# Optimization experiments

Hardware: AMD Instinct MI355X
Metric: run time of the kernel (lower is better)

The kernel has to match this reference:

```python
import jax, jax.numpy as jnp
from jax import lax

D_MODEL = 1024
BATCH = 4
SEQ = 4096
DEPTH = 4
DEC_BATCH = 128
DEC_SEQ = 8
PAST_LEN = 8192

N_MIXERS = 3
N_ATTN = (DEPTH + 2) // 3
N_RGLRU = (DEPTH + 1) // 3
N_SCONV = DEPTH // 3

HEAD_DIM = 64
N_HEADS = D_MODEL // HEAD_DIM
N_KV_HEADS = max(1, N_HEADS // 8)
GQA_GROUP = N_HEADS // N_KV_HEADS
Q_DIM = N_HEADS * HEAD_DIM
KV_DIM = N_KV_HEADS * HEAD_DIM
WINDOW = 128
ROPE_THETA = 10000.0
NEG_INF = -1e30

D_RNN = D_MODEL
RG_BLOCKS = 4
RG_BLOCK_W = D_RNN // RG_BLOCKS
RG_CONV_W = 4
RG_C = 8.0

D_SCONV = D_MODEL
SCONV_W = 3

D_FF = -(-8 * D_MODEL // (3 * 256)) * 256

EPS = 1e-6


def rmsnorm(x, g):
    xf = x.astype(jnp.float32)
    y = xf * lax.rsqrt(jnp.mean(xf * xf, axis=-1, keepdims=True) + EPS)
    return (y * g.astype(jnp.float32)).astype(x.dtype)


def rope(x, pos):
    half = HEAD_DIM // 2
    inv = ROPE_THETA ** (-jnp.arange(half, dtype=jnp.float32) / half)
    ang = pos.astype(jnp.float32)[:, None] * inv[None, :]
    cos = jnp.cos(ang)[None, :, None, :]
    sin = jnp.sin(ang)[None, :, None, :]
    xf = x.astype(jnp.float32)
    x1, x2 = xf[..., :half], xf[..., half:]
    out = jnp.concatenate([x1 * cos - x2 * sin, x2 * cos + x1 * sin], axis=-1)
    return out.astype(x.dtype)


def swa_project(h, w_qkv, b_qkv, pos):
    B, T, _ = h.shape
    qkv = h @ w_qkv + b_qkv
    q = qkv[..., :Q_DIM].reshape(B, T, N_HEADS, HEAD_DIM)
    k = qkv[..., Q_DIM:Q_DIM + KV_DIM].reshape(B, T, N_KV_HEADS, HEAD_DIM)
    v = qkv[..., Q_DIM + KV_DIM:].reshape(B, T, N_KV_HEADS, HEAD_DIM)
    q = rope(q, pos).reshape(B, T, N_KV_HEADS, GQA_GROUP, HEAD_DIM)
    k = rope(k, pos)
    return q, k, v


def attn_core(q, k, v, mask, sinks):
    s = jnp.einsum('...qkgd,...skd->...kgqs', q.astype(jnp.float32), k.astype(jnp.float32)) * (HEAD_DIM ** -0.5)
    s = jnp.where(mask, s, NEG_INF)
    sink = jnp.broadcast_to(sinks.astype(jnp.float32).reshape(N_KV_HEADS, GQA_GROUP, 1, 1), s.shape[:-1] + (1,))
    p = jax.nn.softmax(jnp.concatenate([s, sink], axis=-1), axis=-1)[..., :-1]
    return jnp.einsum('...kgqs,...skd->...qkgd', p.astype(v.dtype), v)


def swa_prompt(h, w_qkv, b_qkv, w_o, b_o, sinks):
    B, T, _ = h.shape
    pos = jnp.arange(T, dtype=jnp.int32)
    q, k, v = swa_project(h, w_qkv, b_qkv, pos)
    nb = T // WINDOW
    qb = q.reshape(B, nb, WINDOW, N_KV_HEADS, GQA_GROUP, HEAD_DIM)
    kb = k.reshape(B, nb, WINDOW, N_KV_HEADS, HEAD_DIM)
    vb = v.reshape(B, nb, WINDOW, N_KV_HEADS, HEAD_DIM)
    kk = jnp.concatenate([jnp.concatenate([jnp.zeros_like(kb[:, :1]), kb[:, :-1]], axis=1), kb], axis=2)
    vv = jnp.concatenate([jnp.concatenate([jnp.zeros_like(vb[:, :1]), vb[:, :-1]], axis=1), vb], axis=2)
    i = jnp.arange(WINDOW)[:, None]
    c = jnp.arange(2 * WINDOW)[None, :]
    diff = i + WINDOW - c
    blk = jnp.arange(nb)[:, None, None]
    mask = (diff >= 0) & (diff < WINDOW) & (blk * WINDOW + c - WINDOW >= 0)
    o = attn_core(qb, kk, vv, mask[:, None, None], sinks)
    out = o.reshape(B, T, Q_DIM) @ w_o + b_o
    return out, k[:, T - WINDOW:], v[:, T - WINDOW:]


def swa_sample(h, ck, cv, w_qkv, b_qkv, w_o, b_o, sinks):
    B, T, _ = h.shape
    pos = PAST_LEN + jnp.arange(T, dtype=jnp.int32)
    q, k, v = swa_project(h, w_qkv, b_qkv, pos)
    kk = jnp.concatenate([ck.astype(k.dtype), k], axis=1)
    vv = jnp.concatenate([cv.astype(v.dtype), v], axis=1)
    i = jnp.arange(T)[:, None]
    c = jnp.arange(WINDOW + T)[None, :]
    diff = i + WINDOW - c
    mask = (diff >= 0) & (diff < WINDOW)
    o = attn_core(q, kk, vv, mask, sinks)
    out = o.reshape(B, T, Q_DIM) @ w_o + b_o
    return out, kk[:, T:], vv[:, T:]


def causal_dwconv(u, buf, w):
    T = u.shape[1]
    kw = w.shape[0]
    ext = jnp.concatenate([buf.astype(u.dtype), u], axis=1)
    y = ext[:, 0:T] * w[0]
    for j in range(1, kw):
        y = y + ext[:, j:j + T] * w[j]
    return y, ext[:, -(kw - 1):]


def linear_recurrence(a, b, h0):
    def combine(left, right):
        a1, b1 = left
        a2, b2 = right
        return a1 * a2, a2 * b1 + b2
    a_cum, b_cum = lax.associative_scan(combine, (a, b), axis=1)
    return a_cum * h0[:, None] + b_cum


def rglru_mixer(h, h0, conv_buf, w_gate, w_in, conv_w, conv_b, wa, ba, wx, bx, lam, w_out):
    B, T, _ = h.shape
    gate = jax.nn.gelu(h @ w_gate)
    u, new_buf = causal_dwconv(h @ w_in, conv_buf, conv_w)
    u = u + conv_b
    ub = u.reshape(B, T, RG_BLOCKS, RG_BLOCK_W)
    r = jax.nn.sigmoid(jnp.einsum('btnd,nde->btne', ub, wa).reshape(B, T, D_RNN) + ba)
    ig = jax.nn.sigmoid(jnp.einsum('btnd,nde->btne', ub, wx).reshape(B, T, D_RNN) + bx)
    log_a = RG_C * r.astype(jnp.float32) * jax.nn.log_sigmoid(lam.astype(jnp.float32))
    a = jnp.exp(log_a)
    mult = jnp.sqrt(-jnp.expm1(2.0 * log_a))
    hs = linear_recurrence(a, mult * (ig * u).astype(jnp.float32), h0.astype(jnp.float32))
    y = (hs.astype(h.dtype) * gate) @ w_out
    return y, hs[:, -1].astype(h0.dtype), new_buf


def sconv_mixer(h, buf, w_in, conv_w, w_out):
    bcx = h @ w_in
    bg = bcx[..., :D_SCONV]
    cg = bcx[..., D_SCONV:2 * D_SCONV]
    xv = bcx[..., 2 * D_SCONV:]
    y, new_buf = causal_dwconv(cg * xv, buf, conv_w)
    return (bg * y) @ w_out, new_buf


def swiglu(h, wg, wu, wd):
    return (jax.nn.silu(h @ wg) * (h @ wu)) @ wd


def setup_inputs(seed: int = 0) -> dict:
    key = jax.random.key(seed)
    keys = iter(jax.random.split(key, 64))

    def nrm(shape, scale):
        return scale * jax.random.normal(next(keys), shape, jnp.float32)

    x_prompt = nrm((BATCH, SEQ, D_MODEL), 1.0)
    x_sample = nrm((DEC_BATCH, DEC_SEQ, D_MODEL), 1.0)
    cache_k = nrm((N_ATTN, DEC_BATCH, WINDOW, N_KV_HEADS, HEAD_DIM), 1.0)
    cache_v = nrm((N_ATTN, DEC_BATCH, WINDOW, N_KV_HEADS, HEAD_DIM), 1.0)
    state_rglru_h = nrm((N_RGLRU, DEC_BATCH, D_RNN), 0.5)
    state_rglru_conv = nrm((N_RGLRU, DEC_BATCH, RG_CONV_W - 1, D_RNN), 1.0)
    state_shortconv = nrm((N_SCONV, DEC_BATCH, SCONV_W - 1, D_SCONV), 1.0)
    norm_mixer = 1.0 + nrm((DEPTH, D_MODEL), 0.02)
    norm_ffn = 1.0 + nrm((DEPTH, D_MODEL), 0.02)
    norm_final = 1.0 + nrm((D_MODEL,), 0.02)
    attn_w_qkv = nrm((N_ATTN, D_MODEL, Q_DIM + 2 * KV_DIM), D_MODEL ** -0.5)
    attn_b_qkv = nrm((N_ATTN, Q_DIM + 2 * KV_DIM), 0.02)
    attn_w_o = nrm((N_ATTN, Q_DIM, D_MODEL), Q_DIM ** -0.5)
    attn_b_o = nrm((N_ATTN, D_MODEL), 0.02)
    attn_sinks = nrm((N_ATTN, N_HEADS), 0.5)
    rglru_w_gate = nrm((N_RGLRU, D_MODEL, D_RNN), D_MODEL ** -0.5)
    rglru_w_in = nrm((N_RGLRU, D_MODEL, D_RNN), D_MODEL ** -0.5)
    rglru_conv_w = nrm((N_RGLRU, RG_CONV_W, D_RNN), RG_CONV_W ** -0.5)
    rglru_conv_b = nrm((N_RGLRU, D_RNN), 0.02)
    rglru_wa = nrm((N_RGLRU, RG_BLOCKS, RG_BLOCK_W, RG_BLOCK_W), RG_BLOCK_W ** -0.5)
    rglru_ba = nrm((N_RGLRU, D_RNN), 0.02)
    rglru_wx = nrm((N_RGLRU, RG_BLOCKS, RG_BLOCK_W, RG_BLOCK_W), RG_BLOCK_W ** -0.5)
    rglru_bx = nrm((N_RGLRU, D_RNN), 0.02)
    a_c = jax.random.uniform(next(keys), (N_RGLRU, D_RNN), jnp.float32, 0.9, 0.999)
    sig = a_c ** (1.0 / RG_C)
    rglru_lambda = jnp.log(sig) - jnp.log1p(-sig)
    rglru_w_out = nrm((N_RGLRU, D_RNN, D_MODEL), D_RNN ** -0.5)
    sconv_w_in = nrm((N_SCONV, D_MODEL, 3 * D_SCONV), D_MODEL ** -0.5)
    sconv_conv_w = nrm((N_SCONV, SCONV_W, D_SCONV), SCONV_W ** -0.5)
    sconv_w_out = nrm((N_SCONV, D_SCONV, D_MODEL), D_SCONV ** -0.5)
    ffn_w_gate = nrm((DEPTH, D_MODEL, D_FF), D_MODEL ** -0.5)
    ffn_w_up = nrm((DEPTH, D_MODEL, D_FF), D_MODEL ** -0.5)
    ffn_w_down = nrm((DEPTH, D_FF, D_MODEL), D_FF ** -0.5)
    return {
        "x_prompt": x_prompt, "x_sample": x_sample,
        "cache_k": cache_k, "cache_v": cache_v,
        "state_rglru_h": state_rglru_h, "state_rglru_conv": state_rglru_conv,
        "state_shortconv": state_shortconv,
        "norm_mixer": norm_mixer, "norm_ffn": norm_ffn, "norm_final": norm_final,
        "attn_w_qkv": attn_w_qkv, "attn_b_qkv": attn_b_qkv, "attn_w_o": attn_w_o,
        "attn_b_o": attn_b_o, "attn_sinks": attn_sinks,
        "rglru_w_gate": rglru_w_gate, "rglru_w_in": rglru_w_in, "rglru_conv_w": rglru_conv_w,
        "rglru_conv_b": rglru_conv_b, "rglru_wa": rglru_wa, "rglru_ba": rglru_ba,
        "rglru_wx": rglru_wx, "rglru_bx": rglru_bx, "rglru_lambda": rglru_lambda,
        "rglru_w_out": rglru_w_out,
        "sconv_w_in": sconv_w_in, "sconv_conv_w": sconv_conv_w, "sconv_w_out": sconv_w_out,
        "ffn_w_gate": ffn_w_gate, "ffn_w_up": ffn_w_up, "ffn_w_down": ffn_w_down,
    }


def reference(x_prompt, x_sample, cache_k, cache_v, state_rglru_h, state_rglru_conv, state_shortconv,
              norm_mixer, norm_ffn, norm_final,
              attn_w_qkv, attn_b_qkv, attn_w_o, attn_b_o, attn_sinks,
              rglru_w_gate, rglru_w_in, rglru_conv_w, rglru_conv_b, rglru_wa, rglru_ba,
              rglru_wx, rglru_bx, rglru_lambda, rglru_w_out,
              sconv_w_in, sconv_conv_w, sconv_w_out,
              ffn_w_gate, ffn_w_up, ffn_w_down):
    xp, xs = x_prompt, x_sample
    Bp = xp.shape[0]
    kp_l, vp_l, ks_l, vs_l = [], [], [], []
    hp_l, hs_l, rcp_l, rcs_l = [], [], [], []
    scp_l, scs_l = [], []
    for i in range(DEPTH):
        kind = i % N_MIXERS
        j = i // N_MIXERS
        hp = rmsnorm(xp, norm_mixer[i])
        hs = rmsnorm(xs, norm_mixer[i])
        if kind == 0:
            mp, kp, vp = swa_prompt(hp, attn_w_qkv[j], attn_b_qkv[j], attn_w_o[j], attn_b_o[j], attn_sinks[j])
            ms, ks, vs = swa_sample(hs, cache_k[j], cache_v[j], attn_w_qkv[j], attn_b_qkv[j],
                                    attn_w_o[j], attn_b_o[j], attn_sinks[j])
            kp_l.append(kp); vp_l.append(vp); ks_l.append(ks); vs_l.append(vs)
        elif kind == 1:
            rg = (rglru_w_gate[j], rglru_w_in[j], rglru_conv_w[j], rglru_conv_b[j], rglru_wa[j],
                  rglru_ba[j], rglru_wx[j], rglru_bx[j], rglru_lambda[j], rglru_w_out[j])
            h0p = jnp.zeros((Bp, D_RNN), xp.dtype)
            bufp = jnp.zeros((Bp, RG_CONV_W - 1, D_RNN), xp.dtype)
            mp, hfp, rcp = rglru_mixer(hp, h0p, bufp, *rg)
            ms, hfs, rcs = rglru_mixer(hs, state_rglru_h[j], state_rglru_conv[j], *rg)
# ... rest of the reference not shown
```

## Files before the change

### kernel.hip

```cpp
#include <hip/hip_runtime.h>
#include <hip/hip_cooperative_groups.h>
#include <cstdint>
#include <cstdio>
namespace cg = cooperative_groups;
#ifndef REP_MASK
#define REP_MASK 0
#endif
constexpr int NSPLIT_MIX = 4, NSPLIT_FFN = 8;
#ifndef EXTRA_SYNC
#define EXTRA_SYNC 0
#endif

#define LAS __attribute__((address_space(3)))
typedef unsigned short bf16_t;
typedef short bf16x8 __attribute__((ext_vector_type(8)));
typedef short s16x4 __attribute__((ext_vector_type(4)));
typedef float f32x4 __attribute__((ext_vector_type(4)));
typedef float f32x2 __attribute__((ext_vector_type(2)));
typedef float f32x16 __attribute__((ext_vector_type(16)));
typedef unsigned u32x4 __attribute__((ext_vector_type(4)));
typedef unsigned u32x2 __attribute__((ext_vector_type(2)));

constexpr int DM = 1024, MP = 16384, MS = 1024, M = MP + MS, SEQ = 4096, DFF = 2816, NQKV = 1280;
constexpr float EPS = 1e-6f, LOG2E = 1.4426950408889634f;
constexpr size_t MiB = 1u << 20;
constexpr size_t WS_ROPE = 1 * MiB;
constexpr size_t WS_SS = 5 * MiB;
constexpr size_t WS_ZB = 3 * MiB + 65536;
constexpr size_t WS_C8 = 3 * MiB;
constexpr size_t WS_WQKV = 8 * MiB;
constexpr size_t WS_WO = 13 * MiB;
constexpr size_t WS_WFU = 17 * MiB;
constexpr size_t WS_WFD = 61 * MiB;
constexpr size_t WS_WRG1 = 83 * MiB, WS_WRG2 = 87 * MiB, WS_WRG3 = 88 * MiB, WS_WSC1 = 90 * MiB, WS_WSC2 = 96 * MiB;
constexpr size_t WS_XN = 98 * MiB;
constexpr size_t SLOT = 34 * MiB;
constexpr size_t WS_S0 = 132 * MiB, WS_S1 = WS_S0 + SLOT, WS_S2 = WS_S1 + SLOT, WS_S3 = WS_S2 + SLOT;
constexpr size_t O_KP = 17825792, O_VP = 17956864, O_KS = 18087936, O_VS = 22282240, O_HP = 26476544, O_HS = 26480640,
                 O_RCP = 26611712, O_RCS = 26624000, O_SCP = 27017216, O_SCS = 27025408;

constexpr int LDS_BYTES = 131072 + 1024;

__device__ __forceinline__ unsigned cvt_pk_bf16(float lo, float hi) { unsigned r; asm volatile("v_cvt_pk_bf16_f32 %0, %1, %2" : "=v"(r) : "v"(lo), "v"(hi)); return r; }
__device__ __forceinline__ float bf2f(unsigned short v) { return __uint_as_float(((unsigned)v) << 16); }
__device__ __forceinline__ float bflo(unsigned w) { return __uint_as_float(w << 16); }
__device__ __forceinline__ float bfhi(unsigned w) { return __uint_as_float(w & 0xffff0000u); }
__device__ __forceinline__ float fast_sigmoid(float x) { return __builtin_amdgcn_rcpf(1.0f + __builtin_amdgcn_exp2f(-x * LOG2E)); }
__device__ __forceinline__ float wave_sum(float v) {
#pragma unroll
    for (int o = 1; o < 64; o <<= 1) v += __shfl_xor(v, o);
    return v;
}

namespace pg8 {
constexpr int BM = 256, BK = 64, HALF = 128, HTB = HALF * BK * 2, STAGE_BYTES = 8 * HTB;
__device__ __forceinline__ int lds_byte(int r, int c) { const int st = (r >> 4) * 2 + (c >> 5), rr = r & 15, cc = c & 31, ob = rr * 64 + cc * 2; return st * 1024 + (ob ^ (((ob >> 9) & 1) << 5)); }
__device__ __forceinline__ void stage_rc(int b, int& R, int& C) { const int st = b / 1024, sb = b % 1024, swz = sb ^ (((sb >> 9) & 1) << 5); R = (st >> 1) * 16 + swz / 64; C = (st & 1) * 32 + (swz % 64) / 2; }
__device__ __forceinline__ int perm32(int rho) { const int n = rho >> 4, i = rho & 15; return 8 * (i >> 2) + 4 * n + (i & 3); }

struct Unit { int pm, pn, nt, aux; const char* a; const char* b; };

struct GSched {
    const char* A; const char* Bt; int lda, ldb, nN, nt, mode, G, c, nsplit; unsigned* cnt;
    __device__ __forceinline__ bool next(int i, Unit& u) const {
        int L = i * G + c; const int nP = 64 * nN; int kt0 = 0; u.nt = nt; u.aux = 0;
        if (mode == 1) {
            const int nS = 4 * nsplit * nN;
            if (L < nS) {
                const int sl = L % nsplit; u.pn = (L / nsplit) % nN; u.pm = 64 + (L / nsplit) / nN; u.aux = 1 + sl;
                const int q = (nt / (2 * nsplit)) * 2, extra = (nt - nsplit * q) >> 1;
                u.nt = sl < extra ? q + 2 : q; kt0 = sl < extra ? sl * (q + 2) : extra * (q + 2) + (sl - extra) * q;
            } else {
                L -= nS; if (L >= nP) return false;
                const int g = L / (8 * nN), r = L - g * 8 * nN; u.pm = 8 * g + (r & 7); u.pn = r >> 3;
            }
        } else if (L < nP) { const int g = L / (8 * nN), r = L - g * 8 * nN; u.pm = 8 * g + (r & 7); u.pn = r >> 3; }
        else { L -= nP; if (L >= 4 * nN) return false; u.pm = 64 + (L & 3); u.pn = L >> 2; }
        u.a = A + ((size_t)u.pm * 256 * lda + (size_t)kt0 * 64 + (mode == 2 ? 256 * (u.pn >> 1) : 0)) * 2;
        u.b = Bt + ((size_t)u.pn * 256 * ldb + (size_t)kt0 * 64) * 2;
        return true;
    }
};

template <int LDA, int LDB, class Epi>
__device__ __forceinline__ void gemm_phase(LAS unsigned char* lds, const GSched& S, const Epi& E, const int tid) {
    const int wid = __builtin_amdgcn_readfirstlane(tid >> 6), lane = tid & 63, wr = wid >> 2, wc = wid & 3, fr = lane & 15, fq = lane >> 4;
    constexpr int lda = LDA, ldb = LDB;
    unsigned voffA[2], voffB[2];
#pragma unroll
    for (int i = 0; i < 2; ++i) { int R, C; stage_rc(tid * 16 + i * 8192, R, C); const int Rb = Epi::PERM ? ((R & ~31) + perm32(R & 31)) : R;
// ... 32 lines not shown
    PG8_WAIT_V(2); PG8_BAR;
    PG8_STAGE(PG8_SB(1, 0), cB + kstep, voffB); PG8_STAGE(PG8_SA(1, 0), cA + kstep, voffA); PG8_STAGE(PG8_SB(1, 1), cB + hstepB + kstep, voffB);
    PG8_WAIT_V(6); PG8_BAR;
    for (;;) {
        const bool has_next = S.next(ui + 1, nxt);
        const char* nA = has_next ? nxt.a : cA; const char* nB = has_next ? nxt.b : cB;
        const int nt = cur.nt;
        for (int t = 0; t < nt; t += 2) {
            const bool last = (t == nt - 2);
            const char* a1 = cA + (size_t)(t + 1) * kstep;
            const char* a2 = last ? nA : cA + (size_t)(t + 2) * kstep; const char* b2 = last ? nB : cB + (size_t)(t + 2) * kstep;
            const char* a3 = a2 + kstep; const char* b3 = b2 + kstep;
            PG8_LDB(B0, 0, 0); PG8_LDB(B1, 0, 1); PG8_SCHED; PG8_LDA(At, 0, 0); PG8_STAGE(PG8_SA(1, 1), a1 + hstepA, voffA);
            PG8_WAIT_V(8); PG8_WAIT_L(0); PG8_BAR; PG8_MMA(0, 0, At, B0); PG8_MMA(0, 1, At, B1); PG8_BAR; PG8_SCHED;
            PG8_LDA(At, 0, 1); PG8_STAGE(PG8_SB(0, 0), b2, voffB); PG8_STAGE(PG8_SB(0, 1), b2 + hstepB, voffB); PG8_STAGE(PG8_SA(0, 0), a2, voffA);
            PG8_WAIT_V(8); PG8_WAIT_L(0); PG8_BAR; PG8_MMA(1, 0, At, B0); PG8_MMA(1, 1, At, B1); PG8_BAR; PG8_SCHED;
            PG8_LDB(B0, 1, 0); PG8_LDB(B1, 1, 1); PG8_SCHED; PG8_LDA(At, 1, 0); PG8_STAGE(PG8_SA(0, 1), a2 + hstepA, voffA);
            PG8_WAIT_V(8); PG8_WAIT_L(0); PG8_BAR; PG8_MMA(0, 0, At, B0); PG8_MMA(0, 1, At, B1); PG8_BAR; PG8_SCHED;
            PG8_LDA(At, 1, 1); PG8_STAGE(PG8_SB(1, 0), b3, voffB); PG8_STAGE(PG8_SB(1, 1), b3 + hstepB, voffB); PG8_STAGE(PG8_SA(1, 0), a3, voffA);
            PG8_WAIT_V(8); PG8_WAIT_L(0); PG8_BAR; PG8_MMA(1, 0, At, B0); PG8_MMA(1, 1, At, B1); PG8_BAR; PG8_SCHED;
        }
        if (wr == 0) PG8_BAR;
        E(acc, cur, wr, wc, fr, fq);
        if (cur.aux != 0 && S.cnt) {
            asm volatile("s_waitcnt vmcnt(0)" ::: "memory");
            if (lane == 0) __hip_atomic_fetch_add(S.cnt, 1u, __ATOMIC_RELAXED, __HIP_MEMORY_SCOPE_AGENT);
        }
        if (!has_next) break;
#pragma unroll
        for (int a = 0; a < 2; ++a)
#pragma unroll
            for (int b = 0; b < 2; ++b)
#pragma unroll
                for (int m = 0; m < 4; ++m)
#pragma unroll
                    for (int n = 0; n < 2; ++n) acc[a][b][m][n] = (f32x4){0.f, 0.f, 0.f, 0.f};
        cur = nxt; cA = nA; cB = nB; ++ui;
        if (wr == 1) PG8_BAR;
    }
    PG8_WAIT_V(0);
    PG8_BAR;
#undef PG8_SA
#undef PG8_SB
#undef PG8_STAGE
#undef PG8_LDA
#undef PG8_LDB
#undef PG8_MMA
#undef PG8_WAIT_V
#undef PG8_WAIT_L
#undef PG8_BAR
#undef PG8_SCHED
}

struct EpiQKV {
    static constexpr bool PERM = true;
    bf16_t* O; const float* bias; const float* rope; const float* rstd;
    __device__ __forceinline__ void operator()(const f32x4 (&acc)[2][2][4][2], const Unit& u, int wr, int wc, int fr, int fq) const {
        const int H = 4 * u.pn + wc, colb = H * 64 + 8 * fq;
        const f32x4 bl0 = *(const f32x4*)(bias + colb), bl1 = *(const f32x4*)(bias + colb + 4), bh0 = *(const f32x4*)(bias + colb + 32), bh1 = *(const f32x4*)(bias + colb + 36);
        const bool rot = H < 18;
        const int row0 = u.pm * 256 + wr * 64 + fr;
        float rs[8];
#pragma unroll
        for (int g = 0; g < 8; ++g) { const f32x4 sv = *(const f32x4*)(rstd + (size_t)(row0 + (g >> 2) * 128 + (g & 3) * 16) * 16 + 4 * fq);
            float s = (sv.x + sv.y) + (sv.z + sv.w); s += __shfl_xor(s, 16); s += __shfl_xor(s, 32); rs[g] = 1.0f / sqrtf(s * (1.f / DM) + EPS); }
        f32x4 cs[2][4];
#define QKV_LOADCS(g, b) do { const int row_ = row0 + ((g) >> 2) * 128 + ((g) & 3) * 16; const int pidx_ = row_ < MP ? (row_ & (SEQ - 1)) : SEQ + ((row_ - MP) & 7); \
            const float* rp_ = rope + (size_t)pidx_ * 64 + 8 * fq; cs[b][0] = *(const f32x4*)(rp_); cs[b][1] = *(const f32x4*)(rp_ + 4); cs[b][2] = *(const f32x4*)(rp_ + 32); cs[b][3] = *(const f32x4*)(rp_ + 36); } while (0)
        QKV_LOADCS(0, 0);
#pragma unroll
        for (int g = 0; g < 8; ++g) {
            const int ai = g >> 2, m = g & 3, b = g & 1;
            if (g + 1 < 8) QKV_LOADCS(g + 1, b ^ 1);
            const int row = row0 + ai * 128 + m * 16;
            f32x4 c0 = cs[b][0], c1 = cs[b][1], s0 = cs[b][2], s1 = cs[b][3];
            if (!rot) { c0 = (f32x4){1.f, 1.f, 1.f, 1.f}; c1 = c0; s0 = (f32x4){0.f, 0.f, 0.f, 0.f}; s1 = s0; }
            const float r = rs[g];
            const f32x4 l0 = acc[ai][0][m][0] * r + bl0, l1 = acc[ai][0][m][1] * r + bl1, h0 = acc[ai][1][m][0] * r + bh0, h1 = acc[ai][1][m][1] * r + bh1;
            const f32x4 ol0 = l0 * c0 - h0 * s0, ol1 = l1 * c1 - h1 * s1, oh0 = h0 * c0 + l0 * s0, oh1 = h1 * c1 + l1 * s1;
            bf16_t* op = O + (size_t)row * NQKV + colb;
            u32x4 w; w.x = cvt_pk_bf16(ol0[0], ol0[1]); w.y = cvt_pk_bf16(ol0[2], ol0[3]); w.z = cvt_pk_bf16(ol1[0], ol1[1]); w.w = cvt_pk_bf16(ol1[2], ol1[3]);
            *(u32x4*)op = w;
            w.x = cvt_pk_bf16(oh0[0], oh0[1]); w.y = cvt_pk_bf16(oh0[2], oh0[3]); w.z = cvt_pk_bf16(oh1[0], oh1[1]); w.w = cvt_pk_bf16(oh1[2], oh1[3]);
            *(u32x4*)(op + 32) = w;
        }
#undef QKV_LOADCS
    }
};
template <int MODE> struct EpiPair {
    static constexpr bool PERM = true;
    bf16_t* O0; bf16_t* O1; const float* rstd;
    __device__ __forceinline__ void operator()(const f32x4 (&acc)[2][2][4][2], const Unit& u, int wr, int wc, int fr, int fq) const {
        const int cc = 32 * wc + 8 * fq;
        float rsv[8];
#pragma unroll
        for (int g = 0; g < 8; ++g) { const f32x4 sv = *(const f32x4*)(rstd + (size_t)(u.pm * 256 + wr * 64 + fr + (g >> 2) * 128 + (g & 3) * 16) * 16 + 4 * fq);
            float s = (sv.x + sv.y) + (sv.z + sv.w); s += __shfl_xor(s, 16); s += __shfl_xor(s, 32); rsv[g] = 1.0f / sqrtf(s * (1.f / DM) + EPS); }
#pragma unroll
        for (int ai = 0; ai < 2; ++ai)
#pragma unroll
            for (int m = 0; m < 4; ++m) {
                const size_t row = (size_t)(u.pm * 256 + ai * 128 + wr * 64 + m * 16 + fr);
                const float rs = rsv[ai * 4 + m];
                f32x4 p0 = acc[ai][0][m][0] * rs, p1 = acc[ai][0][m][1] * rs, q0 = acc[ai][1][m][0] * rs, q1 = acc[ai][1][m][1] * rs;
                u32x4 w;
                if (MODE == 0) {
                    const float c1 = -rs * LOG2E, c2 = rs * rs;
                    const f32x4 a0 = acc[ai][0][m][0], a1 = acc[ai][0][m][1], b0 = acc[ai][1][m][0], b1 = acc[ai][1][m][1];
                    f32x4 t0 = a0 * c1, t1 = a1 * c1;
#pragma unroll
                    for (int j = 0; j < 4; ++j) { t0[j] = __builtin_amdgcn_exp2f(t0[j]); t1[j] = __builtin_amdgcn_exp2f(t1[j]); }
                    t0 = t0 + 1.0f; t1 = t1 + 1.0f;
#pragma unroll
                    for (int j = 0; j < 4; ++j) { t0[j] = __builtin_amdgcn_rcpf(t0[j]); t1[j] = __builtin_amdgcn_rcpf(t1[j]); }
                    p0 = (a0 * b0) * c2 * t0; p1 = (a1 * b1) * c2 * t1;
                    w.x = cvt_pk_bf16(p0[0], p0[1]); w.y = cvt_pk_bf16(p0[2], p0[3]); w.z = cvt_pk_bf16(p1[0], p1[1]); w.w = cvt_pk_bf16(p1[2], p1[3]);
                    *(u32x4*)(O0 + row * DFF + 128 * u.pn + cc) = w;
                } else if (MODE == 1) {
#pragma unroll
                    for (int j = 0; j < 4; ++j) { float x = p0[j]; p0[j] = x * fast_sigmoid(1.5957691216f * (x + 0.044715f * x * x * x)); x = p1[j]; p1[j] = x * fast_sigmoid(1.5957691216f * (x + 0.044715f * x * x * x)); }
// ... 77 lines not shown
                float ss = 0.f;
#pragma unroll
                for (int bj = 0; bj < 2; ++bj)
#pragma unroll
                    for (int n = 0; n < 2; ++n) {
                        const f32x4 v = xin[b][bj * 2 + n] + acc[ai][bj][m][n] + bv[bj][n];
                        u32x2 w; w.x = cvt_pk_bf16(v[0], v[1]); w.y = cvt_pk_bf16(v[2], v[3]); *(u32x2*)(bp + bj * 128 + n * 16) = w;
                        ss += (v[0] * v[0] + v[1] * v[1]) + (v[2] * v[2] + v[3] * v[3]);
                    }
                ss += __shfl_xor(ss, 16); ss += __shfl_xor(ss, 32);
                if (fq == 0) SS[row * 16 + u.pn * 4 + wc] = ss;
            }
#undef RES_LOAD
        } else {
            float* pp = PART + (size_t)(u.aux - 1) * MS * DM;
#pragma unroll
            for (int ai = 0; ai < 2; ++ai)
#pragma unroll
                for (int m = 0; m < 4; ++m) {
                    float* xp = pp + (size_t)(u.pm * 256 - MP + ai * 128 + wr * 64 + m * 16 + fr) * DM + col0;
#pragma unroll
                    for (int bj = 0; bj < 2; ++bj)
#pragma unroll
                        for (int n = 0; n < 2; ++n) {
                            const f32x4 v = acc[ai][bj][m][n]; const float* q = xp + bj * 128 + n * 16;
                            asm volatile("global_store_dwordx4 %0, %1, off sc1\n\ts_nop 1" :: "v"(q), "v"(v) : "memory");
                        }
                }
        }
    }
};
}

struct Params { const float* in[31]; float* out; unsigned char* ws; int ph_lo, ph_hi; };

__device__ __forceinline__ unsigned f2bf(float f) { unsigned u = __builtin_bit_cast(unsigned, f); return (u + 0x7fffu + ((u >> 16) & 1u)) >> 16; }
__device__ __forceinline__ unsigned pk2(float lo, float hi) { return f2bf(lo) | (f2bf(hi) << 16); }

struct TItem { const float* S; int Ns, K, n0, k0; bf16_t* WT; const float* gk; };
__device__ __forceinline__ void titem_load(const TItem& t, float (&tv)[32], int lane) {
#pragma unroll
    for (int i = 0; i < 32; ++i) tv[i] = t.S[(size_t)(t.k0 + 2 * i + (lane >> 5)) * t.Ns + (lane & 31)];
}
__device__ __forceinline__ void titem_finish(const TItem& t, const float (&tv)[32], LAS float* scr, int lane) {
    const int c = lane & 7;
    f32x4 g0 = (f32x4){1.f, 1.f, 1.f, 1.f}, g1 = g0;
    if (t.gk) { g0 = *(const f32x4*)(t.gk + t.k0 + 8 * c); g1 = *(const f32x4*)(t.gk + t.k0 + 8 * c + 4); }
#pragma unroll
    for (int i = 0; i < 32; ++i) scr[(2 * i + (lane >> 5)) * 33 + (lane & 31)] = tv[i];
    asm volatile("s_waitcnt lgkmcnt(0)" ::: "memory");
// ... 48 lines not shown
        const bool hn = k < n;
        if (hn) { titem_decode(p, ws, set_item(set, k), nxt); titem_load(nxt, tn, lane); }
        titem_finish(cur, tv, scr, lane);
#pragma unroll
        for (int i = 0; i < 32; ++i) tv[i] = tn[i];
        cur = nxt; has = hn;
    }
}
__device__ __forceinline__ void convert_in_slack(const Params& p, unsigned char* ws, LAS unsigned char* lds, int set, int nU, int vcu, int G, const int tid) {
    const int first = nU % G, nidle = first == 0 ? G : G - first;
    const int k0 = first == 0 ? 0 : first;
    if (vcu < k0) return;
    const int lane = tid & 63, wave = __builtin_amdgcn_readfirstlane(tid >> 6);
    convert_set(p, ws, (LAS float*)(lds + wave * 16384), set, (vcu - k0) * 8 + wave, nidle * 8, lane);
}

__device__ __forceinline__ void prep_phase(const Params& p, LAS unsigned char* lds, int vcu, int G, const int tid) {
    const int lane = tid & 63, wave = __builtin_amdgcn_readfirstlane(tid >> 6);
    LAS float* scr = (LAS float*)(lds + wave * 16384);
    const int gw = vcu * 8 + wave, NGW = G * 8;
    unsigned char* ws = p.ws;
    convert_set(p, ws, scr, 0, gw, NGW, lane);
    {
        float* SSp = (float*)(ws + WS_SS);
        for (int m = gw; m < M; m += NGW) {
            const float* src = m < MP ? p.in[0] + (size_t)m * DM : p.in[1] + (size_t)(m - MP) * DM;
            f32x4 v[4]; float s = 0.f;
#pragma unroll
            for (int j = 0; j < 4; ++j) { v[j] = *((const f32x4*)src + lane + 64 * j); s += (v[j].x * v[j].x + v[j].y * v[j].y) + (v[j].z * v[j].z + v[j].w * v[j].w); }
            s = wave_sum(s);
            if (lane < 16) SSp[(size_t)m * 16 + lane] = lane == 0 ? s : 0.f;
            u32x2* no = (u32x2*)((bf16_t*)(ws + WS_XN) + (size_t)m * DM) + lane;
#pragma unroll
            for (int j = 0; j < 4; ++j) { u32x2 w; w.x = cvt_pk_bf16(v[j].x, v[j].y); w.y = cvt_pk_bf16(v[j].z, v[j].w); no[64 * j] = w; }
        }
    }
    {
        const int gt = vcu * 512 + tid, NGT = G * 512;
        float* rope = (float*)(ws + WS_ROPE);
        for (int e = gt; e < 4104 * 32; e += NGT) {
            const int pi = e >> 5, d = e & 31; const int pos = pi < SEQ ? pi : 8192 + (pi - SEQ);
            double inv = 1.0; for (int k = 0; k < d; ++k) inv *= 0.7498942093324559;
            const float ang = (float)pos * (float)inv;
            const double rev = (double)ang * 0.15915494309189535; const double fr = rev - __builtin_rint(rev);
            rope[(size_t)pi * 64 + d] = __builtin_amdgcn_cosf((float)fr); rope[(size_t)pi * 64 + 32 + d] = __builtin_amdgcn_sinf((float)fr);
        }
        float* c8 = (float*)(ws + WS_C8);
        for (int e = gt; e < 1024; e += NGT) { const float lam = p.in[23][e]; c8[e] = -8.0f * log1pf(__expf(-lam)) * LOG2E; ((float*)(ws + WS_ZB))[e] = 0.f; }
    }
}

__device__ __forceinline__ void norm_phase(float* X, const float* PART, int nsplit, const float* bias, const float* g, bf16_t* XN, bool final_, int vcu, int G, const int tid) {
    const int lane = tid & 63, wave = tid >> 6;
    const int gw = vcu * 8 + wave, NGW = G * 8;
// ... 17 lines not shown
#pragma unroll
                for (int j = 0; j < 4; ++j) v[j] += pr[64 * j]; }
            if (bias) {
#pragma unroll
                for (int j = 0; j < 4; ++j) v[j] += *((const f32x4*)bias + lane + 64 * j); }
            if (!final_) {
#pragma unroll
                for (int j = 0; j < 4; ++j) xr[64 * j] = v[j]; }
        }
#pragma unroll
        for (int j = 0; j < 4; ++j) s += (v[j].x * v[j].x + v[j].y * v[j].y) + (v[j].z * v[j].z + v[j].w * v[j].w);
        const float rstd = 1.0f / sqrtf(wave_sum(s) * (1.f / DM) + EPS);
        if (final_) {
#pragma unroll
            for (int j = 0; j < 4; ++j) xr[64 * j] = v[j] * rstd * gv[j];
        } else {
            u32x2* no = (u32x2*)(XN + (size_t)m * DM) + lane;
#pragma unroll
            for (int j = 0; j < 4; ++j) { const f32x4 y = v[j] * rstd * gv[j]; u32x2 w; w.x = cvt_pk_bf16(y.x, y.y); w.y = cvt_pk_bf16(y.z, y.w); no[64 * j] = w; }
        }
    }
}

__device__ __forceinline__ void fin_slack(const float* Xin, float* X, const float* PART, int nsplit, const float* bias, bf16_t* XB, float* SS, unsigned* cnt, int nS, int vcu, int G, const int tid) {
    const int first = G > nS ? nS : 0;
    if (vcu < first) return;
    const int lane = tid & 63, wave = tid >> 6;
    if (lane == 0) { unsigned sp = 0; while (__hip_atomic_load(cnt, __ATOMIC_RELAXED, __HIP_MEMORY_SCOPE_AGENT) < (unsigned)(nS * 8) && ++sp < (1u << 20)) __builtin_amdgcn_s_sleep(2); }
    asm volatile("s_waitcnt vmcnt(0)" ::: "memory");
    const int gw = (vcu - first) * 8 + wave, NGW = (G - first) * 8;
    for (int r = gw; r < MS; r += NGW) {
        const int m = MP + r;
        f32x4* xr = (f32x4*)(X + (size_t)m * DM) + lane;
        const f32x4* xi = (const f32x4*)(Xin + (size_t)r * DM) + lane;
        f32x4 v[4]; float s = 0.f;
#pragma unroll
        for (int j = 0; j < 4; ++j) v[j] = xi[64 * j];
#pragma unroll 4
        for (int sl = 0; sl < nsplit; ++sl) { unsigned long long* pr = (unsigned long long*)(PART + ((size_t)sl * MS + r) * DM) + 2 * lane;
#pragma unroll
            for (int j = 0; j < 4; ++j) { const unsigned long long a = __hip_atomic_load(pr + 128 * j, __ATOMIC_RELAXED, __HIP_MEMORY_SCOPE_AGENT), b = __hip_atomic_load(pr + 128 * j + 1, __ATOMIC_RELAXED, __HIP_MEMORY_SCOPE_AGENT);
                v[j] += (f32x4){__uint_as_float((unsigned)a), __uint_as_float((unsigned)(a >> 32)), __uint_as_float((unsigned)b), __uint_as_float((unsigned)(b >> 32))}; } }
#pragma unroll
        for (int j = 0; j < 4; ++j) v[j] += *((const f32x4*)bias + lane + 64 * j);
        u32x2* no = (u32x2*)(XB + (size_t)m * DM) + lane;
#pragma unroll
        for (int j = 0; j < 4; ++j) { xr[64 * j] = v[j]; u32x2 w; w.x = cvt_pk_bf16(v[j].x, v[j].y); w.y = cvt_pk_bf16(v[j].z, v[j].w); no[64 * j] = w;
            s += (v[j].x * v[j].x + v[j].y * v[j].y) + (v[j].z * v[j].z + v[j].w * v[j].w); }
        s = wave_sum(s);
        if (lane < 16) SS[(size_t)m * 16 + lane] = lane == 0 ? s : 0.f;
    }
}

constexpr int KS_PITCH = 72, VT_PITCH = 260;
constexpr int ATT_KS = 0, ATT_VT = 256 * KS_PITCH * 2;
__device__ __forceinline__ void attn_phase(const Params& p, LAS unsigned char* lds, int j, int vcu, int G, const int tid) {
    const int lane = tid & 63, wave = __builtin_amdgcn_readfirstlane(tid >> 6), l31 = lane & 31, hi = lane >> 5;
    const bf16_t* QKV = (const bf16_t*)(p.ws + WS_S0);
    bf16_t* O = (bf16_t*)(p.ws + WS_S2);
    LAS bf16_t* Ks = (LAS bf16_t*)(lds + ATT_KS);
    LAS bf16_t* Vt = (LAS bf16_t*)(lds + ATT_VT);
    const float* ck = p.in[2] + (size_t)j * 128 * 128 * 128;
    const float* cv = p.in[3] + (size_t)j * 128 * 128 * 128;
    {
        const int gt = vcu * 512 + tid, NGT = G * 512;
        float* kp = p.out + O_KP + (size_t)j * 65536; float* vp = p.out + O_VP + (size_t)j * 65536;
        for (int e = gt; e < 65536; e += NGT) { const int d = e & 127, t = (e >> 7) & 127, b = e >> 14; const size_t src = (size_t)(b * SEQ + SEQ - 128 + t) * NQKV + 1024 + d;
            kp[e] = bf2f(QKV[src]); vp[e] = bf2f(QKV[src + 128]); }
        float* ksn = p.out + O_KS + (size_t)j * 2097152; float* vsn = p.out + O_VS + (size_t)j * 2097152;
        f32x4 kv4[4], vv4[4];
#pragma unroll
        for (int it = 0; it < 4; ++it) {
            const int e4 = gt + it * NGT;
// ... 261 lines not shown
        unsigned nloc = b.st[0], nx = b.st[1];
        if (nloc == 0u) { xcd_barrier_complete(bar, b.x, nloc, nx); b.st[0] = nloc; b.st[1] = nx; }
        const unsigned old = xb_add(&bar[XB_XSUB(b.x)], 1u);
        const unsigned gen = old / nloc;
        if (old + 1u == (gen + 1u) * nloc) {
            __builtin_amdgcn_fence(__ATOMIC_RELEASE, "agent");
            asm volatile("s_waitcnt vmcnt(0)" ::: "memory");
            const unsigned og = xb_add(&bar[XB_TOP], 1u);
            const unsigned tg = og / nx;
            if (og + 1u == (tg + 1u) * nx) xb_add(&bar[XB_TOPGEN], 1u);
            else XB_SPIN(xb_ld(&bar[XB_TOPGEN]) == tg, bar);
            __builtin_amdgcn_fence(__ATOMIC_ACQUIRE, "agent");
            xb_add(&bar[XB_XGEN(b.x)], 1u);
            asm volatile("s_waitcnt vmcnt(0)" ::: "memory");
        } else {
            XB_SPIN(xb_ld(&bar[XB_XGEN(b.x)]) == gen, bar);
            __builtin_amdgcn_fence(__ATOMIC_ACQUIRE, "agent");
            asm volatile("s_waitcnt vmcnt(0)" ::: "memory");
        }
    }
    __syncthreads();
}

enum Op { OP_PREP, OP_QKV, OP_ATTN, OP_RG1, OP_RGCONV, OP_RGGATES, OP_RGSCAN, OP_SC1, OP_SCCONV, OP_RESID_MIX, OP_FFNUP, OP_RESID_FFN, OP_NORM_FINAL };
constexpr int NSTEPS = 24;
constexpr int CW_CNT = 3584;

__global__ void __launch_bounds__(512, 2) mega_fwd(Params p) {
    extern __shared__ __attribute__((aligned(16))) unsigned char lds_raw[];
    LAS unsigned char* lds = (LAS unsigned char*)lds_raw;
    const int G0 = gridDim.x, bx = blockIdx.x;
    volatile LAS unsigned* MISC = (volatile LAS unsigned*)(lds + 131072);
    if (threadIdx.x < 32) MISC[threadIdx.x] = 0u;
    __syncthreads();
    XcdBarrier bar = xcd_barrier_post((unsigned*)p.ws, MISC + 8);
    const int vcu0 = (G0 % 8 == 0) ? (bx % 8) * (G0 / 8) + bx / 8 : bx;
#if REP_MASK
    for (int it_ = 2 * p.ph_lo; it_ < 2 * p.ph_hi; ++it_) { const int step = it_ >> 1;
#else
    for (int step = p.ph_lo; step < p.ph_hi; ++step) {
#endif
        int tid = threadIdx.x, G = G0, vcu = vcu0; unsigned char* ws = p.ws; float* X = p.out;
        asm volatile("" : "+v"(tid)); asm volatile("" : "+s"(G)); asm volatile("" : "+s"(vcu)); asm volatile("" : "+s"(ws)); asm volatile("" : "+s"(X));
        bf16_t* XN = (bf16_t*)(ws + WS_XN);
        float* PART = (float*)(ws + WS_S3);
        int op, layer = 0;
        if (step == 0) op = OP_PREP;
        else if (step == NSTEPS - 1) { op = OP_NORM_FINAL; layer = 3; }
        else {
            int s = step - 1, li;
            if (s < 5) { layer = 0; li = s; } else if (s < 12) { layer = 1; li = s - 5; } else if (s < 17) { layer = 2; li = s - 12; } else { layer = 3; li = s - 17; }
            const int kind = layer % 3, nmix = kind == 1 ? 4 : 2;
            if (li < nmix) op = kind == 0 ? (li == 0 ? OP_QKV : OP_ATTN) : kind == 1 ? (OP_RG1 + li) : (li == 0 ? OP_SC1 : OP_SCCONV);
            else op = OP_RESID_MIX + (li - nmix);
        }
        const int kind = layer % 3, j = layer / 3;
#if REP_MASK
        if ((it_ & 1) && !((REP_MASK >> op) & 1)) continue;
#endif
        pg8::GSched S; S.G = G; S.c = vcu; S.mode = 0; S.nsplit = NSPLIT_MIX; S.cnt = nullptr; S.lda = DM; S.ldb = DM; S.nt = 16; S.A = (const char*)XN;
        switch (op) {
        case OP_PREP: prep_phase(p, lds, vcu, G, tid); break;
        case OP_QKV: { S.Bt = (const char*)(ws + WS_WQKV + (size_t)j * NQKV * 1024 * 2); S.nN = 5;
            pg8::EpiQKV E{(bf16_t*)(ws + WS_S0), p.in[11] + j * NQKV, (const float*)(ws + WS_ROPE), (const float*)(ws + WS_SS)};
            pg8::gemm_phase<DM, DM>(lds, S, E, tid);
            if (layer == 0) convert_in_slack(p, ws, lds, 1, 68 * 5, vcu, G, tid); } break;
        case OP_ATTN: attn_phase(p, lds, j, vcu, G, tid); break;
        case OP_RG1: { S.Bt = (const char*)(ws + WS_WRG1); S.nN = 8;
            pg8::EpiPair<1> E{(bf16_t*)(ws + WS_S0), (bf16_t*)(ws + WS_S1), (const float*)(ws + WS_SS)};
            pg8::gemm_phase<DM, DM>(lds, S, E, tid);
            convert_in_slack(p, ws, lds, 2, 68 * 8, vcu, G, tid); } break;
        case OP_RGCONV: rgconv_phase(p, vcu, G, tid); break;
        case OP_RGGATES: { S.A = (const char*)(ws + WS_S3); S.Bt = (const char*)(ws + WS_WRG2); S.ldb = 256; S.nN = 8; S.nt = 4; S.mode = 2;
            pg8::EpiRgGates E{(const bf16_t*)(ws + WS_S3), (bf16_t*)(ws + WS_S1), (bf16_t*)(ws + WS_S2), p.in[20], p.in[22], (const float*)(ws + WS_C8)};
            pg8::gemm_phase<DM, 256>(lds, S, E, tid);
            convert_in_slack(p, ws, lds, 3, 68 * 8, vcu, G, tid); } break;
        case OP_RGSCAN: rgscan_phase(p, lds, vcu, G, tid); break;
        case OP_SC1: { S.Bt = (const char*)(ws + WS_WSC1); S.nN = 12;
            pg8::EpiPair<2> E{(bf16_t*)(ws + WS_S0), (bf16_t*)(ws + WS_S1), (const float*)(ws + WS_SS)};
            pg8::gemm_phase<DM, DM>(lds, S, E, tid);
            convert_in_slack(p, ws, lds, 4, 68 * 12, vcu, G, tid); } break;
        case OP_SCCONV: scconv_phase(p, vcu, G, tid); break;
        case OP_RESID_MIX: {
            const float* bias = (const float*)(ws + WS_ZB); S.nN = 4; S.mode = 1;
            if (kind == 0) { S.A = (const char*)(ws + WS_S2); S.Bt = (const char*)(ws + WS_WO + (size_t)j * 1024 * 1024 * 2); bias = p.in[13] + j * DM; }
            else if (kind == 1) { S.A = (const char*)(ws + WS_S0); S.Bt = (const char*)(ws + WS_WRG3); }
            else { S.A = (const char*)(ws + WS_S2); S.Bt = (const char*)(ws + WS_WSC2); }
            S.cnt = (unsigned*)ws + CW_CNT + 64 * (2 * layer);
            if (layer == 0) { pg8::EpiResid<true> E{p.in[0], PART, bias, XN, (float*)(ws + WS_SS)}; pg8::gemm_phase<DM, DM>(lds, S, E, tid); }
            else { pg8::EpiResid<false> E{nullptr, PART, bias, XN, (float*)(ws + WS_SS)}; pg8::gemm_phase<DM, DM>(lds, S, E, tid); }
            fin_slack(layer == 0 ? p.in[1] : X + (size_t)MP * DM, X, PART, NSPLIT_MIX, bias, XN, (float*)(ws + WS_SS), S.cnt, 16 * NSPLIT_MIX, vcu, G, tid);
            } break;
        case OP_RESID_FFN: {
            S.nN = 4; S.mode = 1; S.nsplit = NSPLIT_FFN; S.A = (const char*)(ws + WS_S0); S.lda = DFF; S.ldb = DFF; S.nt = 44; S.Bt = (const char*)(ws + WS_WFD + (size_t)layer * 1024 * DFF * 2);
            S.cnt = (unsigned*)ws + CW_CNT + 64 * (2 * layer + 1);
            pg8::EpiResid<false> E{nullptr, PART, (const float*)(ws + WS_ZB), XN, (float*)(ws + WS_SS)};
            pg8::gemm_phase<DFF, DFF>(lds, S, E, tid);
            fin_slack(X + (size_t)MP * DM, X, PART, NSPLIT_FFN, (const float*)(ws + WS_ZB), XN, (float*)(ws + WS_SS), S.cnt, 16 * NSPLIT_FFN, vcu, G, tid); } break;
        case OP_FFNUP: { S.Bt = (const char*)(ws + WS_WFU + (size_t)layer * 5632 * 1024 * 2); S.nN = 22;
            pg8::EpiPair<0> E{(bf16_t*)(ws + WS_S0), nullptr, (const float*)(ws + WS_SS)};
            pg8::gemm_phase<DM, DM>(lds, S, E, tid); } break;
        case OP_NORM_FINAL: norm_phase(X, PART, 0, nullptr, p.in[9], XN, true, vcu, G, tid); break;
        }
#if REP_MASK
        xcd_barrier(bar);
#else
        if (step + 1 < p.ph_hi) xcd_barrier(bar);
#endif
#if EXTRA_SYNC
        xcd_barrier(bar);
#endif
    }
}

#ifndef MK_N_LAUNCHES
#define MK_N_LAUNCHES 1
#endif
extern "C" void kernel_launch(void* const* d_in, const int* in_sizes, int n_in, void* d_out, int out_size, void* d_ws, size_t ws_size, hipStream_t stream) {
    static int grid = 0;
    if (grid == 0) {
        int dev = 0, cus = 0, per_cu = 0;
        hipGetDevice(&dev);
        hipDeviceGetAttribute(&cus, hipDeviceAttributeMultiprocessorCount, dev);
        hipFuncSetAttribute((const void*)mega_fwd, hipFuncAttributeMaxDynamicSharedMemorySize, LDS_BYTES);
        hipOccupancyMaxActiveBlocksPerMultiprocessor(&per_cu, (const void*)mega_fwd, 512, LDS_BYTES);
// ... 18 lines not shown
```

Baseline: 2.120 ms.

## Replace atomic-counter split-K finish with separate barrier-synced norm phase

Removes the per-unit atomic counter and spin-wait that let slack CUs finish the split-K residual rows inside the GEMM phase. A separate phase after a grid barrier now reduces the partials and writes a precomputed per-row rstd array, also covering the prompt rows. GEMM epilogues then read a single rstd value instead of reducing 16 partial sums with shuffles. The split-K units are scheduled first on their own blocks. This adds seven grid barriers per forward pass in exchange for removing the spin-waits and simplifying the epilogues.

```diff
diff --git a/kernel.hip b/kernel.hip
--- a/kernel.hip
+++ b/kernel.hip
@@ -25,6 +25,7 @@
 constexpr float EPS = 1e-6f, LOG2E = 1.4426950408889634f;
 constexpr size_t MiB = 1u << 20;
 constexpr size_t WS_ROPE = 1 * MiB;
+constexpr size_t WS_RSTD = 4 * MiB;
 constexpr size_t WS_SS = 5 * MiB;
 constexpr size_t WS_ZB = 3 * MiB + 65536;
 constexpr size_t WS_C8 = 3 * MiB;
@@ -61,11 +62,15 @@
 struct Unit { int pm, pn, nt, aux; const char* a; const char* b; };
 
 struct GSched {
-    const char* A; const char* Bt; int lda, ldb, nN, nt, mode, G, c, nsplit; unsigned* cnt;
+    const char* A; const char* Bt; int lda, ldb, nN, nt, mode, G, c, nsplit, c2;
     __device__ __forceinline__ bool next(int i, Unit& u) const {
         int L = i * G + c; const int nP = 64 * nN; int kt0 = 0; u.nt = nt; u.aux = 0;
         if (mode == 1) {
             const int nS = 4 * nsplit * nN;
+            const bool hasS = (nS <= G) && (c2 < nS);
+            if (nS <= G) {
+                if (hasS && i == 0) L = c2; else L = nS + (i - (hasS ? 1 : 0)) * G + c;
+            }
             if (L < nS) {
                 const int sl = L % nsplit; u.pn = (L / nsplit) % nN; u.pm = 64 + (L / nsplit) / nN; u.aux = 1 + sl;
                 const int q = (nt / (2 * nsplit)) * 2, extra = (nt - nsplit * q) >> 1;
@@ -144,10 +149,6 @@
         }
         if (wr == 0) PG8_BAR;
         E(acc, cur, wr, wc, fr, fq);
-        if (cur.aux != 0 && S.cnt) {
-            asm volatile("s_waitcnt vmcnt(0)" ::: "memory");
-            if (lane == 0) __hip_atomic_fetch_add(S.cnt, 1u, __ATOMIC_RELAXED, __HIP_MEMORY_SCOPE_AGENT);
-        }
         if (!has_next) break;
 #pragma unroll
         for (int a = 0; a < 2; ++a)
@@ -184,8 +185,7 @@
         const int row0 = u.pm * 256 + wr * 64 + fr;
         float rs[8];
 #pragma unroll
-        for (int g = 0; g < 8; ++g) { const f32x4 sv = *(const f32x4*)(rstd + (size_t)(row0 + (g >> 2) * 128 + (g & 3) * 16) * 16 + 4 * fq);
-            float s = (sv.x + sv.y) + (sv.z + sv.w); s += __shfl_xor(s, 16); s += __shfl_xor(s, 32); rs[g] = 1.0f / sqrtf(s * (1.f / DM) + EPS); }
+        for (int g = 0; g < 8; ++g) rs[g] = rstd[row0 + (g >> 2) * 128 + (g & 3) * 16];
         f32x4 cs[2][4];
 #define QKV_LOADCS(g, b) do { const int row_ = row0 + ((g) >> 2) * 128 + ((g) & 3) * 16; const int pidx_ = row_ < MP ? (row_ & (SEQ - 1)) : SEQ + ((row_ - MP) & 7); \
             const float* rp_ = rope + (size_t)pidx_ * 64 + 8 * fq; cs[b][0] = *(const f32x4*)(rp_); cs[b][1] = *(const f32x4*)(rp_ + 4); cs[b][2] = *(const f32x4*)(rp_ + 32); cs[b][3] = *(const f32x4*)(rp_ + 36); } while (0)
@@ -216,8 +216,7 @@
         const int cc = 32 * wc + 8 * fq;
         float rsv[8];
 #pragma unroll
-        for (int g = 0; g < 8; ++g) { const f32x4 sv = *(const f32x4*)(rstd + (size_t)(u.pm * 256 + wr * 64 + fr + (g >> 2) * 128 + (g & 3) * 16) * 16 + 4 * fq);
-            float s = (sv.x + sv.y) + (sv.z + sv.w); s += __shfl_xor(s, 16); s += __shfl_xor(s, 32); rsv[g] = 1.0f / sqrtf(s * (1.f / DM) + EPS); }
+        for (int g = 0; g < 8; ++g) rsv[g] = rstd[u.pm * 256 + wr * 64 + fr + (g >> 2) * 128 + (g & 3) * 16];
 #pragma unroll
         for (int ai = 0; ai < 2; ++ai)
 #pragma unroll
@@ -341,10 +340,7 @@
 #pragma unroll
                     for (int bj = 0; bj < 2; ++bj)
 #pragma unroll
-                        for (int n = 0; n < 2; ++n) {
-                            const f32x4 v = acc[ai][bj][m][n]; const float* q = xp + bj * 128 + n * 16;
-                            asm volatile("global_store_dwordx4 %0, %1, off sc1\n\ts_nop 1" :: "v"(q), "v"(v) : "memory");
-                        }
+                        for (int n = 0; n < 2; ++n) *(f32x4*)(xp + bj * 128 + n * 16) = acc[ai][bj][m][n];
                 }
         }
     }
@@ -439,14 +435,14 @@
     unsigned char* ws = p.ws;
     convert_set(p, ws, scr, 0, gw, NGW, lane);
     {
-        float* SSp = (float*)(ws + WS_SS);
+        float* rstd = (float*)(ws + WS_RSTD);
         for (int m = gw; m < M; m += NGW) {
             const float* src = m < MP ? p.in[0] + (size_t)m * DM : p.in[1] + (size_t)(m - MP) * DM;
             f32x4 v[4]; float s = 0.f;
 #pragma unroll
             for (int j = 0; j < 4; ++j) { v[j] = *((const f32x4*)src + lane + 64 * j); s += (v[j].x * v[j].x + v[j].y * v[j].y) + (v[j].z * v[j].z + v[j].w * v[j].w); }
             s = wave_sum(s);
-            if (lane < 16) SSp[(size_t)m * 16 + lane] = lane == 0 ? s : 0.f;
+            if (lane == 0) rstd[m] = 1.0f / sqrtf(s * (1.f / DM) + EPS);
             u32x2* no = (u32x2*)((bf16_t*)(ws + WS_XN) + (size_t)m * DM) + lane;
 #pragma unroll
             for (int j = 0; j < 4; ++j) { u32x2 w; w.x = cvt_pk_bf16(v[j].x, v[j].y); w.y = cvt_pk_bf16(v[j].z, v[j].w); no[64 * j] = w; }
@@ -510,13 +506,9 @@
     }
 }
 
-__device__ __forceinline__ void fin_slack(const float* Xin, float* X, const float* PART, int nsplit, const float* bias, bf16_t* XB, float* SS, unsigned* cnt, int nS, int vcu, int G, const int tid) {
-    const int first = G > nS ? nS : 0;
-    if (vcu < first) return;
+__device__ __forceinline__ void fin_phase(const float* Xin, float* X, const float* PART, int nsplit, const float* bias, bf16_t* XB, const float* SS, float* rstd, int vcu, int G, const int tid) {
     const int lane = tid & 63, wave = tid >> 6;
-    if (lane == 0) { unsigned sp = 0; while (__hip_atomic_load(cnt, __ATOMIC_RELAXED, __HIP_MEMORY_SCOPE_AGENT) < (unsigned)(nS * 8) && ++sp < (1u << 20)) __builtin_amdgcn_s_sleep(2); }
-    asm volatile("s_waitcnt vmcnt(0)" ::: "memory");
-    const int gw = (vcu - first) * 8 + wave, NGW = (G - first) * 8;
+    const int gw = vcu * 8 + wave, NGW = G * 8;
     for (int r = gw; r < MS; r += NGW) {
         const int m = MP + r;
         f32x4* xr = (f32x4*)(X + (size_t)m * DM) + lane;
@@ -525,18 +517,25 @@
 #pragma unroll
         for (int j = 0; j < 4; ++j) v[j] = xi[64 * j];
 #pragma unroll 4
-        for (int sl = 0; sl < nsplit; ++sl) { unsigned long long* pr = (unsigned long long*)(PART + ((size_t)sl * MS + r) * DM) + 2 * lane;
-#pragma unroll
-            for (int j = 0; j < 4; ++j) { const unsigned long long a = __hip_atomic_load(pr + 128 * j, __ATOMIC_RELAXED, __HIP_MEMORY_SCOPE_AGENT), b = __hip_atomic_load(pr + 128 * j + 1, __ATOMIC_RELAXED, __HIP_MEMORY_SCOPE_AGENT);
-                v[j] += (f32x4){__uint_as_float((unsigned)a), __uint_as_float((unsigned)(a >> 32)), __uint_as_float((unsigned)b), __uint_as_float((unsigned)(b >> 32))}; } }
-#pragma unroll
-        for (int j = 0; j < 4; ++j) v[j] += *((const f32x4*)bias + lane + 64 * j);
+        for (int sl = 0; sl < nsplit; ++sl) { const f32x4* pr = (const f32x4*)(PART + ((size_t)sl * MS + r) * DM) + lane;
+#pragma unroll
+            for (int j = 0; j < 4; ++j) v[j] += pr[64 * j]; }
+        if (bias) {
+#pragma unroll
+            for (int j = 0; j < 4; ++j) v[j] += *((const f32x4*)bias + lane + 64 * j); }
         u32x2* no = (u32x2*)(XB + (size_t)m * DM) + lane;
 #pragma unroll
         for (int j = 0; j < 4; ++j) { xr[64 * j] = v[j]; u32x2 w; w.x = cvt_pk_bf16(v[j].x, v[j].y); w.y = cvt_pk_bf16(v[j].z, v[j].w); no[64 * j] = w;
             s += (v[j].x * v[j].x + v[j].y * v[j].y) + (v[j].z * v[j].z + v[j].w * v[j].w); }
         s = wave_sum(s);
-        if (lane < 16) SS[(size_t)m * 16 + lane] = lane == 0 ? s : 0.f;
+        if (lane == 0) rstd[m] = 1.0f / sqrtf(s * (1.f / DM) + EPS);
+    }
+    const int gt = vcu * 512 + tid, NGT = G * 512;
+    for (int m = NGT - 1 - gt; m < MP; m += NGT) {
+        const f32x4* sp = (const f32x4*)(SS + (size_t)m * 16);
+        const f32x4 a = sp[0], b = sp[1], c = sp[2], d = sp[3];
+        const float s = ((a.x + a.y) + (a.z + a.w)) + ((b.x + b.y) + (b.z + b.w)) + ((c.x + c.y) + (c.z + c.w)) + ((d.x + d.y) + (d.z + d.w));
+        rstd[m] = 1.0f / sqrtf(s * (1.f / DM) + EPS);
     }
 }
 
@@ -844,9 +843,8 @@
     __syncthreads();
 }
 
-enum Op { OP_PREP, OP_QKV, OP_ATTN, OP_RG1, OP_RGCONV, OP_RGGATES, OP_RGSCAN, OP_SC1, OP_SCCONV, OP_RESID_MIX, OP_FFNUP, OP_RESID_FFN, OP_NORM_FINAL };
-constexpr int NSTEPS = 24;
-constexpr int CW_CNT = 3584;
+enum Op { OP_PREP, OP_QKV, OP_ATTN, OP_RG1, OP_RGCONV, OP_RGGATES, OP_RGSCAN, OP_SC1, OP_SCCONV, OP_RESID_MIX, OP_NORM_F, OP_FFNUP, OP_RESID_FFN, OP_NORM_M };
+constexpr int NSTEPS = 31;
 
 __global__ void __launch_bounds__(512, 2) mega_fwd(Params p) {
     extern __shared__ __attribute__((aligned(16))) unsigned char lds_raw[];
@@ -868,10 +866,9 @@
         float* PART = (float*)(ws + WS_S3);
         int op, layer = 0;
         if (step == 0) op = OP_PREP;
-        else if (step == NSTEPS - 1) { op = OP_NORM_FINAL; layer = 3; }
         else {
             int s = step - 1, li;
-            if (s < 5) { layer = 0; li = s; } else if (s < 12) { layer = 1; li = s - 5; } else if (s < 17) { layer = 2; li = s - 12; } else { layer = 3; li = s - 17; }
+            if (s < 7) { layer = 0; li = s; } else if (s < 16) { layer = 1; li = s - 7; } else if (s < 23) { layer = 2; li = s - 16; } else { layer = 3; li = s - 23; }
             const int kind = layer % 3, nmix = kind == 1 ? 4 : 2;
             if (li < nmix) op = kind == 0 ? (li == 0 ? OP_QKV : OP_ATTN) : kind == 1 ? (OP_RG1 + li) : (li == 0 ? OP_SC1 : OP_SCCONV);
             else op = OP_RESID_MIX + (li - nmix);
@@ -880,16 +877,16 @@
 #if REP_MASK
         if ((it_ & 1) && !((REP_MASK >> op) & 1)) continue;
 #endif
-        pg8::GSched S; S.G = G; S.c = vcu; S.mode = 0; S.nsplit = NSPLIT_MIX; S.cnt = nullptr; S.lda = DM; S.ldb = DM; S.nt = 16; S.A = (const char*)XN;
+        pg8::GSched S; S.G = G; S.c = vcu; S.c2 = (int)blockIdx.x; S.mode = 0; S.nsplit = NSPLIT_MIX; S.lda = DM; S.ldb = DM; S.nt = 16; S.A = (const char*)XN;
         switch (op) {
         case OP_PREP: prep_phase(p, lds, vcu, G, tid); break;
         case OP_QKV: { S.Bt = (const char*)(ws + WS_WQKV + (size_t)j * NQKV * 1024 * 2); S.nN = 5;
-            pg8::EpiQKV E{(bf16_t*)(ws + WS_S0), p.in[11] + j * NQKV, (const float*)(ws + WS_ROPE), (const float*)(ws + WS_SS)};
+            pg8::EpiQKV E{(bf16_t*)(ws + WS_S0), p.in[11] + j * NQKV, (const float*)(ws + WS_ROPE), (const float*)(ws + WS_RSTD)};
             pg8::gemm_phase<DM, DM>(lds, S, E, tid);
             if (layer == 0) convert_in_slack(p, ws, lds, 1, 68 * 5, vcu, G, tid); } break;
         case OP_ATTN: attn_phase(p, lds, j, vcu, G, tid); break;
         case OP_RG1: { S.Bt = (const char*)(ws + WS_WRG1); S.nN = 8;
-            pg8::EpiPair<1> E{(bf16_t*)(ws + WS_S0), (bf16_t*)(ws + WS_S1), (const float*)(ws + WS_SS)};
+            pg8::EpiPair<1> E{(bf16_t*)(ws + WS_S0), (bf16_t*)(ws + WS_S1), (const float*)(ws + WS_RSTD)};
             pg8::gemm_phase<DM, DM>(lds, S, E, tid);
             convert_in_slack(p, ws, lds, 2, 68 * 8, vcu, G, tid); } break;
         case OP_RGCONV: rgconv_phase(p, vcu, G, tid); break;
@@ -899,7 +896,7 @@
             convert_in_slack(p, ws, lds, 3, 68 * 8, vcu, G, tid); } break;
         case OP_RGSCAN: rgscan_phase(p, lds, vcu, G, tid); break;
         case OP_SC1: { S.Bt = (const char*)(ws + WS_WSC1); S.nN = 12;
-            pg8::EpiPair<2> E{(bf16_t*)(ws + WS_S0), (bf16_t*)(ws + WS_S1), (const float*)(ws + WS_SS)};
+            pg8::EpiPair<2> E{(bf16_t*)(ws + WS_S0), (bf16_t*)(ws + WS_S1), (const float*)(ws + WS_RSTD)};
             pg8::gemm_phase<DM, DM>(lds, S, E, tid);
             convert_in_slack(p, ws, lds, 4, 68 * 12, vcu, G, tid); } break;
         case OP_SCCONV: scconv_phase(p, vcu, G, tid); break;
@@ -908,21 +905,20 @@
             if (kind == 0) { S.A = (const char*)(ws + WS_S2); S.Bt = (const char*)(ws + WS_WO + (size_t)j * 1024 * 1024 * 2); bias = p.in[13] + j * DM; }
             else if (kind == 1) { S.A = (const char*)(ws + WS_S0); S.Bt = (const char*)(ws + WS_WRG3); }
             else { S.A = (const char*)(ws + WS_S2); S.Bt = (const char*)(ws + WS_WSC2); }
-            S.cnt = (unsigned*)ws + CW_CNT + 64 * (2 * layer);
             if (layer == 0) { pg8::EpiResid<true> E{p.in[0], PART, bias, XN, (float*)(ws + WS_SS)}; pg8::gemm_phase<DM, DM>(lds, S, E, tid); }
             else { pg8::EpiResid<false> E{nullptr, PART, bias, XN, (float*)(ws + WS_SS)}; pg8::gemm_phase<DM, DM>(lds, S, E, tid); }
-            fin_slack(layer == 0 ? p.in[1] : X + (size_t)MP * DM, X, PART, NSPLIT_MIX, bias, XN, (float*)(ws + WS_SS), S.cnt, 16 * NSPLIT_MIX, vcu, G, tid);
             } break;
         case OP_RESID_FFN: {
             S.nN = 4; S.mode = 1; S.nsplit = NSPLIT_FFN; S.A = (const char*)(ws + WS_S0); S.lda = DFF; S.ldb = DFF; S.nt = 44; S.Bt = (const char*)(ws + WS_WFD + (size_t)layer * 1024 * DFF * 2);
-            S.cnt = (unsigned*)ws + CW_CNT + 64 * (2 * layer + 1);
             pg8::EpiResid<false> E{nullptr, PART, (const float*)(ws + WS_ZB), XN, (float*)(ws + WS_SS)};
-            pg8::gemm_phase<DFF, DFF>(lds, S, E, tid);
-            fin_slack(X + (size_t)MP * DM, X, PART, NSPLIT_FFN, (const float*)(ws + WS_ZB), XN, (float*)(ws + WS_SS), S.cnt, 16 * NSPLIT_FFN, vcu, G, tid); } break;
+            pg8::gemm_phase<DFF, DFF>(lds, S, E, tid); } break;
+        case OP_NORM_F: fin_phase(layer == 0 ? p.in[1] : X + (size_t)MP * DM, X, PART, NSPLIT_MIX, kind == 0 ? p.in[13] + j * DM : nullptr, XN, (const float*)(ws + WS_SS), (float*)(ws + WS_RSTD), vcu, G, tid); break;
         case OP_FFNUP: { S.Bt = (const char*)(ws + WS_WFU + (size_t)layer * 5632 * 1024 * 2); S.nN = 22;
-            pg8::EpiPair<0> E{(bf16_t*)(ws + WS_S0), nullptr, (const float*)(ws + WS_SS)};
+            pg8::EpiPair<0> E{(bf16_t*)(ws + WS_S0), nullptr, (const float*)(ws + WS_RSTD)};
             pg8::gemm_phase<DM, DM>(lds, S, E, tid); } break;
-        case OP_NORM_FINAL: norm_phase(X, PART, 0, nullptr, p.in[9], XN, true, vcu, G, tid); break;
+        case OP_NORM_M: if (layer == 3) norm_phase(X, PART, NSPLIT_FFN, nullptr, p.in[9], XN, true, vcu, G, tid);
+                        else fin_phase(X + (size_t)MP * DM, X, PART, NSPLIT_FFN, nullptr, XN, (const float*)(ws + WS_SS), (float*)(ws + WS_RSTD), vcu, G, tid);
+                        break;
         }
 #if REP_MASK
         xcd_barrier(bar);
```

Result: faster. 2.068 ms (-2.5%).
